# Kernel tuning notes

Measured on AMD Instinct MI355X. Metric: run time of the kernel, lower is better.

The kernel has to match this reference:

```python
import math
import jax, jax.numpy as jnp
from jax import lax

D_MODEL = 1024
BATCH = 8
SEQ = 2048
DEPTH = 2

CTX_LEN = 256
GRID_W = 64
EPS = 1e-6
HY_WIDTH = 256
HY_ORDER = 2
HY_EMB = 33
HY_BANDS = (HY_EMB - 1) // 2
HY_FILTER_HIDDEN = 64
HY_MIN_DECAY = math.log(1e-2) / 1.5
HY_MAX_DECAY = math.log(1e-2) / 0.3
FN_GROUPS = 4
FN_GROUP_DIM = 64
FN_WIDTH = FN_GROUPS * FN_GROUP_DIM
DA_HEADS = 4
DA_QK_DIM = 64
DA_V_DIM = 2 * DA_QK_DIM
DA_WIDTH = DA_HEADS * DA_V_DIM
ROPE_BASE = 10000.0
Q_BLOCK = 128
N_BRANCH = 3
P_HY = 3 * HY_WIDTH
P_FN = FN_WIDTH
P_Q = DA_HEADS * 2 * DA_QK_DIM
P_K = DA_HEADS * 2 * DA_QK_DIM
P_V = DA_WIDTH
P_GATE = N_BRANCH * D_MODEL
P_IN = P_HY + P_FN + P_Q + P_K + P_V + P_GATE
SPLIT_IDX = (P_HY, P_HY + P_FN, P_HY + P_FN + P_Q, P_HY + P_FN + P_Q + P_K, P_HY + P_FN + P_Q + P_K + P_V)
PEER_HEADS = 8
PEER_NKEYS = 128
PEER_EXPERTS = PEER_NKEYS * PEER_NKEYS
PEER_DQ = 256
PEER_TOPK = 16
PEER_CHUNK = 128


def rms_norm(x, g):
    x32 = x.astype(jnp.float32)
    y = x32 * lax.rsqrt(jnp.mean(x32 * x32, axis=-1, keepdims=True) + EPS)
    return (y * g.astype(jnp.float32)).astype(x.dtype)


def modulate(x, g, shift, scale):
    return rms_norm(x, g) * (1 + scale) + shift


def short_conv(z, w, b):
    zp = jnp.pad(z, ((0, 0), (1, 1), (0, 0)))
    return zp[:, :-2] * w[0] + zp[:, 1:-1] * w[1] + zp[:, 2:] * w[2] + b


def hyena_kernels(L, w1, b1, freq, w2, b2, w3):
    f32 = lambda a: a.astype(jnp.float32)
    pos = jnp.arange(L, dtype=jnp.float32)
    t = pos / max(L - 1, 1)
    w = 2.0 * math.pi * pos / L
    f = jnp.linspace(1e-4, HY_BANDS - 1, HY_BANDS, dtype=jnp.float32)
    feats = jnp.concatenate([t[:, None], jnp.cos(w[:, None] * f), -jnp.sin(w[:, None] * f)], axis=-1)
    fr = f32(freq)
    h = jnp.sin(fr * (feats @ f32(w1) + f32(b1)))
    h = jnp.sin(fr * (h @ f32(w2) + f32(b2)))
    h = (h @ f32(w3)).reshape(L, 2, HY_ORDER, HY_WIDTH)
    deltas = jnp.abs(jnp.linspace(HY_MIN_DECAY, HY_MAX_DECAY, HY_WIDTH, dtype=jnp.float32))
    h = h * jnp.exp(-t[:, None, None, None] * deltas)
    k = jnp.concatenate([h[:, 0], jnp.zeros((1, HY_ORDER, HY_WIDTH), jnp.float32), h[:0:-1, 1]], axis=0)
    k = k / jnp.sum(jnp.abs(k), axis=0, keepdims=True)
    return jnp.fft.rfft(k, axis=0)


def hyena_mix(u, kf, bias):
    L = u.shape[1]
    v, x1, x2 = jnp.split(u.astype(jnp.float32), 3, axis=-1)
    z = v
    for o, gate in enumerate((x1, x2)):
        zf = jnp.fft.rfft(z, n=2 * L, axis=1)
        conv = jnp.fft.irfft(zf * kf[:, o], n=2 * L, axis=1)[:, :L]
        z = gate * (conv + bias[o].astype(jnp.float32) * z)
    return z.astype(u.dtype)


def fourier_mix(z):
    B, L, _ = z.shape
    zg = z.astype(jnp.float32).reshape(B, L, FN_GROUPS, FN_GROUP_DIM)
    y = jnp.fft.fftn(zg, axes=(1, 3), norm='ortho').real
    return y.reshape(B, L, FN_WIDTH).astype(z.dtype)


def axial_rope(L):
    rows = L // GRID_W
    row = jnp.repeat(jnp.arange(rows), GRID_W).astype(jnp.float32)
    col = jnp.tile(jnp.arange(GRID_W), rows).astype(jnp.float32)
    half = DA_QK_DIM // 2
    inv = ROPE_BASE ** (-jnp.arange(0, half, 2, dtype=jnp.float32) / half)
    ang = jnp.stack([row[:, None] * inv, col[:, None] * inv], axis=1)
    return jnp.cos(ang), jnp.sin(ang)


def apply_rope(x, cos, sin):
    shp = x.shape
    xr = x.astype(jnp.float32).reshape(shp[:-1] + (2, 2, DA_QK_DIM // 4))
    x1, x2 = xr[..., 0, :], xr[..., 1, :]
    cc = cos[None, :, None, None]
    ss = sin[None, :, None, None]
    out = jnp.stack([x1 * cc - x2 * ss, x2 * cc + x1 * ss], axis=-2)
    return out.reshape(shp).astype(x.dtype)


def split_in(h):
    B, L, _ = h.shape
    hy, fn, q, k, v, gates = jnp.split(h, SPLIT_IDX, axis=-1)
    q = q.reshape(B, L, DA_HEADS, 2, DA_QK_DIM)
    k = k.reshape(B, L, DA_HEADS, 2, DA_QK_DIM)
    v = v.reshape(B, L, DA_HEADS, DA_V_DIM)
    return hy, fn, q, k, v, gates


def heads_first(a):
    return jnp.moveaxis(a, 2, 1)


def diff_attend(q, k, v, lam_val):
    s = jnp.einsum('bhqcd,bhkcd->bhcqk', q, k).astype(jnp.float32) * (DA_QK_DIM ** -0.5)
    p = jax.nn.softmax(s, axis=-1)
    a = p[:, :, 0] - lam_val * p[:, :, 1]
    return jnp.einsum('bhqk,bhkd->bhqd', a.astype(v.dtype), v)


def diff_out(o, g_sub, lam_init):
    B, H, L, _ = o.shape
    o = rms_norm(o, g_sub) * (1.0 - lam_init)
    return jnp.moveaxis(o, 1, 2).reshape(B, L, DA_WIDTH)


def merge(hy_o, fn_o, at_o, gates, w_hy, w_fn, w_at, w_out):
    g = jax.nn.sigmoid(gates.astype(jnp.float32)).astype(gates.dtype)
    g1, g2, g3 = jnp.split(g, N_BRANCH, axis=-1)
    y = g1 * (hy_o @ w_hy) + g2 * (fn_o @ w_fn) + g3 * (at_o @ w_at)
    return y @ w_out


def peer(t, wq, keys, u, v):
    T = t.shape[0]
    q = (t @ wq).reshape(T, PEER_HEADS, 2, PEER_DQ // 2)
    s = jnp.einsum('thpd,hpnd->thpn', q, keys).astype(jnp.float32)
    s1, i1 = lax.top_k(s[:, :, 0], PEER_TOPK)
    s2, i2 = lax.top_k(s[:, :, 1], PEER_TOPK)
    cand = (s1[..., :, None] + s2[..., None, :]).reshape(T, PEER_HEADS, PEER_TOPK * PEER_TOPK)
    sc, ci = lax.top_k(cand, PEER_TOPK)
    e1 = jnp.take_along_axis(i1, ci // PEER_TOPK, axis=-1)
    e2 = jnp.take_along_axis(i2, ci % PEER_TOPK, axis=-1)
    idx = (e1 * PEER_NKEYS + e2).reshape(T, PEER_HEADS * PEER_TOPK)
    g = jax.nn.softmax(sc, axis=-1).reshape(T, PEER_HEADS * PEER_TOPK).astype(t.dtype)
    nchunk = T // PEER_CHUNK

    def chunk(args):
        tc, ic, gc = args
        hid = jnp.einsum('td,tkd->tk', tc, u[ic])
        return jnp.einsum('tk,tkd->td', gc * jax.nn.gelu(hid, approximate=False), v[ic])

    y = lax.map(chunk, (t.reshape(nchunk, PEER_CHUNK, -1), idx.reshape(nchunk, PEER_CHUNK, -1),
                        g.reshape(nchunk, PEER_CHUNK, -1)))
    return y.reshape(T, -1)


def setup_inputs(seed: int = 0) -> dict:
    key = jax.random.key(seed)
    ks = jax.random.split(key, 32)
    D = D_MODEL
    L = DEPTH

    def nrm(i, shape, scale):
        return jax.random.normal(ks[i], shape, jnp.float32) * scale

    return {
        'x': nrm(0, (BATCH, SEQ, D), 1.0),
        'c': nrm(1, (BATCH, D), 1.0),
        'ctx': nrm(2, (BATCH, CTX_LEN, D), 1.0),
        'c_ctx': nrm(3, (D,), 1.0),
        'w_ada': nrm(4, (L, D, 6 * D), 0.5 * D ** -0.5),
        'b_ada': nrm(5, (L, 6 * D), 0.02),
        'g_mix': 1.0 + nrm(6, (L, D), 0.02),
        'g_ffn': 1.0 + nrm(7, (L, D), 0.02),
        'w_in': nrm(8, (L, D, P_IN), D ** -0.5),
        'hy_conv_w': nrm(9, (L, 3, P_HY), 0.5),
        'hy_conv_b': nrm(10, (L, P_HY), 0.02),
        'hy_w1': nrm(11, (L, HY_EMB, HY_FILTER_HIDDEN), HY_EMB ** -0.5),
        'hy_b1': nrm(12, (L, HY_FILTER_HIDDEN), 0.02),
        'hy_freq': 1.0 + nrm(13, (L, HY_FILTER_HIDDEN), 0.1),
        'hy_w2': nrm(14, (L, HY_FILTER_HIDDEN, HY_FILTER_HIDDEN), HY_FILTER_HIDDEN ** -0.5),
        'hy_b2': nrm(15, (L, HY_FILTER_HIDDEN), 0.02),
        'hy_w3': nrm(16, (L, HY_FILTER_HIDDEN, 2 * HY_ORDER * HY_WIDTH), HY_FILTER_HIDDEN ** -0.5),
        'hy_bias': nrm(17, (L, HY_ORDER, HY_WIDTH), 0.5),
        'g_q': 1.0 + nrm(18, (L, 2, DA_QK_DIM), 0.02),
        'g_k': 1.0 + nrm(19, (L, 2, DA_QK_DIM), 0.02),
        'lam': nrm(20, (L, 4, DA_QK_DIM), 0.1),
        'g_sub': 1.0 + nrm(21, (L, DA_V_DIM), 0.02),
        'w_hy': nrm(22, (L, HY_WIDTH, D), HY_WIDTH ** -0.5),
        'w_fn': nrm(23, (L, FN_WIDTH, D), FN_WIDTH ** -0.5),
        'w_at': nrm(24, (L, DA_WIDTH, D), DA_WIDTH ** -0.5),
        'w_out': nrm(25, (L, D, D), D ** -0.5),
        'peer_wq': nrm(26, (L, D, PEER_HEADS * PEER_DQ), D ** -0.5),
        'peer_keys': nrm(27, (L, PEER_HEADS, 2, PEER_NKEYS, PEER_DQ // 2), (PEER_DQ // 2) ** -0.5),
        'peer_u': nrm(28, (L, PEER_EXPERTS, D), D ** -0.5),
        'peer_v': nrm(29, (L, PEER_EXPERTS, D), 0.25),
    }


def reference(x, c, ctx, c_ctx, w_ada, b_ada, g_mix, g_ffn, w_in, hy_conv_w, hy_conv_b,
              hy_w1, hy_b1, hy_freq, hy_w2, hy_b2, hy_w3, hy_bias, g_q, g_k, lam, g_sub,
              w_hy, w_fn, w_at, w_out, peer_wq, peer_keys, peer_u, peer_v):
    B, S, D = x.shape
    C = ctx.shape[1]
    cos, sin = axial_rope(S)
    xl, xc = x, ctx
    for l in range(DEPTH):
        last = l == DEPTH - 1
        mod_l = jnp.split((jax.nn.silu(c) @ w_ada[l] + b_ada[l])[:, None, :], 6, axis=-1)
        mod_c = jnp.split((jax.nn.silu(c_ctx) @ w_ada[l] + b_ada[l])[None, None, :], 6, axis=-1)
        lam_init = 0.8 - 0.6 * math.exp(-0.3 * l)
        lf = lam[l].astype(jnp.float32)
        lam_val = jnp.exp(jnp.sum(lf[0] * lf[1])) - jnp.exp(jnp.sum(lf[2] * lf[3])) + lam_init
        hy_args = (hy_w1[l], hy_b1[l], hy_freq[l], hy_w2[l], hy_b2[l], hy_w3[l])

        hy_l, fn_l, q_l, k_l, v_l, gate_l = split_in(modulate(xl, g_mix[l], mod_l[0], mod_l[1]) @ w_in[l])
        hy_c, fn_c, q_c, k_c, v_c, gate_c = split_in(modulate(xc, g_mix[l], mod_c[0], mod_c[1]) @ w_in[l])
        q_l = apply_rope(rms_norm(q_l, g_q[l]), cos, sin)
        k_l = apply_rope(rms_norm(k_l, g_k[l]), cos, sin)
        k_c = heads_first(rms_norm(k_c, g_k[l]))
        v_c = heads_first(v_c)
        k_all = jnp.concatenate([heads_first(k_l), k_c], axis=2)
        v_all = jnp.concatenate([heads_first(v_l), v_c], axis=2)
        qb = heads_first(q_l).reshape(B, DA_HEADS, S // Q_BLOCK, Q_BLOCK, 2, DA_QK_DIM)
        o_l = lax.map(lambda qq: diff_attend(qq, k_all, v_all, lam_val), jnp.moveaxis(qb, 2, 0))
        o_l = jnp.moveaxis(o_l, 0, 2).reshape(B, DA_HEADS, S, DA_V_DIM)
        att_l = diff_out(o_l, g_sub[l], lam_init)
        hyo_l = hyena_mix(short_conv(hy_l, hy_conv_w[l], hy_conv_b[l]), hyena_kernels(S, *hy_args), hy_bias[l])
        mix_l = merge(hyo_l, fourier_mix(fn_l), att_l, gate_l, w_hy[l], w_fn[l], w_at[l], w_out[l])
        if not last:
            q_c = heads_first(rms_norm(q_c, g_q[l]))
            att_c = diff_out(diff_attend(q_c, k_c, v_c, lam_val), g_sub[l], lam_init)
            hyo_c = hyena_mix(short_conv(hy_c, hy_conv_w[l], hy_conv_b[l]), hyena_kernels(C, *hy_args), hy_bias[l])
            mix_c = merge(hyo_c, fourier_mix(fn_c), att_c, gate_c, w_hy[l], w_fn[l], w_at[l], w_out[l])
            xc = xc + mod_c[2] * mix_c
        xl = xl + mod_l[2] * mix_l

        n_l = modulate(xl, g_ffn[l], mod_l[3], mod_l[4]).reshape(B * S, D)
# ... rest of the reference not shown
```

## Files before the change

### kernel.hip

```cpp
#include <hip/hip_runtime.h>
#include <cstdio>
#include <cstdint>
#include <math.h>
#define FK_ONE_LAUNCH 1
namespace fk {
#define FK_LAS __attribute__((address_space(3)))
typedef unsigned short bf16_t;
typedef short bf16x8 __attribute__((ext_vector_type(8)));
typedef float f32x4 __attribute__((ext_vector_type(4)));
typedef float f32x16 __attribute__((ext_vector_type(16)));
typedef unsigned u32x4 __attribute__((ext_vector_type(4)));
typedef unsigned u32x2 __attribute__((ext_vector_type(2)));
#ifndef FK_NB
#define FK_NB 8
#endif
constexpr int NB = FK_NB, SEQ = 2048, DM = 1024, CTX = 256, KALL = SEQ + CTX;
constexpr int NLAT = NB * SEQ, NCTX = NB * CTX, NTOK = NLAT + NCTX;
constexpr int PINF = 5888;
constexpr int R_HY = 0, R_FZ = 768, R_Q = 1280, R_K = 1792, R_V = 2304, R_G = 2816;
constexpr float EPS = 1e-6f;
constexpr int NWAVES = 8, NTHR = 512;
constexpr int TLL = 4224, TLC = 576;

__device__ __forceinline__ unsigned f2bf(float f) { unsigned u = __builtin_bit_cast(unsigned, f); return (u + 0x7fffu + ((u >> 16) & 1u)) >> 16; }
__device__ __forceinline__ unsigned pk2(float lo, float hi) { return f2bf(lo) | (f2bf(hi) << 16); }
__device__ __forceinline__ float bf2f(unsigned short h) { return __builtin_bit_cast(float, (unsigned)h << 16); }
__device__ __forceinline__ float bflo(unsigned w) { return __builtin_bit_cast(float, w << 16); }
__device__ __forceinline__ float bfhi(unsigned w) { return __builtin_bit_cast(float, w & 0xffff0000u); }
typedef __bf16 bf16x2_t __attribute__((ext_vector_type(2)));
__device__ __forceinline__ unsigned cvt_pk_bf16(float lo, float hi) { bf16x2_t v = {(__bf16)lo, (__bf16)hi}; return __builtin_bit_cast(unsigned, v); }
typedef float f32x2 __attribute__((ext_vector_type(2)));
constexpr float SU = 64.f, SV = 4.f;
__device__ __forceinline__ unsigned pk4_fp8(float a, float b, float c, float d) { unsigned w = __builtin_amdgcn_cvt_pk_fp8_f32(a, b, 0, false); return __builtin_amdgcn_cvt_pk_fp8_f32(c, d, w, true); }
__device__ __forceinline__ void cvt16_fp8(const float* src, unsigned char* dst, float sc) {
    const f32x4 x0 = *(const f32x4*)(src), x1 = *(const f32x4*)(src + 4), x2 = *(const f32x4*)(src + 8), x3 = *(const f32x4*)(src + 12);
    u32x4 o; o.x = pk4_fp8(x0[0] * sc, x0[1] * sc, x0[2] * sc, x0[3] * sc); o.y = pk4_fp8(x1[0] * sc, x1[1] * sc, x1[2] * sc, x1[3] * sc);
    o.z = pk4_fp8(x2[0] * sc, x2[1] * sc, x2[2] * sc, x2[3] * sc); o.w = pk4_fp8(x3[0] * sc, x3[1] * sc, x3[2] * sc, x3[3] * sc);
    *(u32x4*)dst = o;
}
__device__ __forceinline__ float wave_sum(float v) {
#pragma unroll
    for (int o = 32; o > 0; o >>= 1) v += __shfl_xor(v, o);
    return v;
}

struct WS {
    size_t ctl, mod, misc, h3l, h3c, tapl, tapc, w_in, w_mrg, w_out, w_q, keys, ub, vb, dftl, dftc;
    size_t xn, nn, hyt, ftl, ftc, q, qc, k, vt, g, attlo, atthi, hyo, fno, y, xl, xc, pq, pidx, pg, stash, end;
};
__host__ __device__ constexpr size_t al(size_t x) { return (x + 4095) / 4096 * 4096; }
__host__ __device__ constexpr WS make_ws() {
    WS w{}; size_t o = 0;
    w.ctl = o; o += 65536;
    w.mod = o; o += al((size_t)2 * 9 * 6144 * 4);
    w.misc = o; o += al((size_t)12 << 20);
    w.tapl = o; o += al((size_t)2 * 2 * 256 * TLL * 2);
// ... 296 lines not shown
        }
    }
    for (size_t i = gt; i < (size_t)1 << 17; i += NGT) {
        const int k = (int)(i & 1023), mc = (int)((i >> 10) & 7), part = (int)((i >> 13) & 1), g = (int)((i >> 14) & 3), l = (int)(i >> 16);
        const float* src = FIN(8) + (size_t)l * 1024 * 5632 + (size_t)k * 5632 + 768 + g * 64;
        f32x4 sv[16];
#pragma unroll
        for (int q = 0; q < 16; ++q) sv[q] = *(const f32x4*)(src + 4 * q);
        const FK_LAS float* tb = part ? stab : ctab;
        bf16_t* dst = wsp<bf16_t>(A, W.w_in) + ((size_t)l * PINF + R_FZ + part * 256 + g * 64 + mc * 8) * 1024 + k;
#pragma unroll 1
        for (int mm = 0; mm < 8; ++mm) { const int m = mc * 8 + mm; float acc = 0.f;
#pragma unroll
            for (int q = 0; q < 16; ++q)
#pragma unroll
                for (int j = 0; j < 4; ++j) acc += sv[q][j] * tb[((m * (4 * q + j)) & 63) * 32];
            dst[(size_t)mm * 1024] = (bf16_t)f2bf(acc); }
    }
    {
        const size_t nUV = (size_t)16384 * 1024 / 16, nK = (size_t)2 * 16 * 128 * 128 / 8;
        for (size_t i0 = gt; i0 < 2 * nUV + nK; i0 += 2 * NGT) {
#pragma unroll
            for (int rep = 0; rep < 2; ++rep) { const size_t i = i0 + rep * NGT; if (i >= 2 * nUV + nK) break;
                if (i < nUV) cvt16_fp8(FIN(28) + i * 16, wsp<unsigned char>(A, W.ub) + i * 16, SU);
                else if (i < 2 * nUV) cvt16_fp8(FIN(29) + (i - nUV) * 16, wsp<unsigned char>(A, W.vb) + (i - nUV) * 16, SV);
                else { const size_t j = i - 2 * nUV; const float* src = FIN(27); bf16_t* dst = wsp<bf16_t>(A, W.keys);
                    const f32x4 x0 = *(const f32x4*)(src + j * 8), x1 = *(const f32x4*)(src + j * 8 + 4);
                    u32x4 o; o.x = pk2(x0[0], x0[1]); o.y = pk2(x0[2], x0[3]); o.z = pk2(x1[0], x1[1]); o.w = pk2(x1[2], x1[3]);
                    *(u32x4*)(dst + j * 8) = o; } }
        }
    }
    for (size_t i = gt; i < (size_t)2048 * 2048 + 256 * 256; i += NGT) {
        const bool big = i < (size_t)2048 * 2048; const size_t j = big ? i : i - (size_t)2048 * 2048; const int L = big ? 2048 : 256, lg = big ? 11 : 8;
        const int k = (int)(j >> lg), t = (int)(j & (L - 1)); const int ti = ((k * t) & (L - 1)) * (2048 / L); const float sc = rsqrtf(64.f * (float)L);
        bf16_t* d = big ? wsp<bf16_t>(A, W.dftl) : wsp<bf16_t>(A, W.dftc);
        d[(size_t)k * 2 * L + t] = (bf16_t)f2bf(sc * ctab[ti]); d[(size_t)k * 2 * L + L + t] = (bf16_t)f2bf(-sc * stab[ti]);
    }
    {
        constexpr int HPP = 4;
        FK_LAS float* h1 = (FK_LAS float*)lds; FK_LAS float* h2 = h1 + HPP * 64; FK_LAS float* ft = h2 + HPP * 64;
        FK_LAS float* w1s = ft + HPP * 33 + 4; FK_LAS float* w2s = w1s + 33 * 64; FK_LAS float* b1s = w2s + 64 * 64; FK_LAS float* b2s = b1s + 64; FK_LAS float* fqs = b2s + 64;
        constexpr int IT_L = 2048 / HPP, IT_C = 256 / HPP, PER = IT_L + IT_C;
        int lcur = -1;
        for (int it = vcu; it < 2 * PER; it += G) {
            const int l = it / PER, r = it % PER, big = r < IT_L, L = big ? 2048 : 256, p0 = (big ? r : r - IT_L) * HPP;
            __syncthreads();
            if (l != lcur) { lcur = l;
                for (int i = tid; i < 33 * 64; i += NTHR) w1s[i] = FIN(11)[l * 33 * 64 + i];
// ... 599 lines not shown
                    const f32x4 b0 = *(const f32x4*)bp, b1 = *(const f32x4*)(bp + 4);
                    *(f32x4*)op = b0 + g0 * acc[ai][bj][m][0]; *(f32x4*)(op + 4) = b1 + g1 * acc[ai][bj][m][1]; } }
        return true;
    }
};
__device__ __forceinline__ void phase_outproj(AP A, FK_LAS unsigned char* lds, int l, int G, int dry) {
    PlainSched S{G, (int)blockIdx.x, l == 0 ? NTT : NTL, 4, 1024, (const char*)wsp<bf16_t>(A, W.y), (const char*)(wsp<bf16_t>(A, W.w_out) + (size_t)l * 1024 * 1024)};
    OutEpi E{FIN(0), FIN(2), A->xl, wsp<float>(A, W.xc), wsp<float>(A, W.mod) + (size_t)l * 9 * 6144, l, dry ? wsp<float>(A, W.g) : A->xl};
    gemm_phase(lds, 1024, S, E);
}
__device__ __forceinline__ void phase_norm(AP A, int l, int vcu, int G) {
    const int tid = opaque_tid(), lane = tid & 63, wave = __builtin_amdgcn_readfirstlane(tid >> 6);
    const int gw = vcu * NWAVES + wave, NGW = G * NWAVES;
    const float* mod = wsp<float>(A, W.mod) + (size_t)l * 9 * 6144;
    const int nrow = l == 0 ? NTOK : NLAT;
    for (int t = gw; t < nrow; t += NGW) {
        const bool lat = t < NLAT; const int mr = lat ? t / SEQ : 8;
        const float* xr = lat ? A->xl + (size_t)t * DM : wsp<float>(A, W.xc) + (size_t)(t - NLAT) * DM;
        modulate_row_bf16(xr, FIN(7) + l * DM, mod + (size_t)mr * 6144 + 4 * 1024, mod + (size_t)mr * 6144 + 3 * 1024, wsp<bf16_t>(A, W.nn) + (size_t)t * DM, lane);
    }
    if (l == 1) {
        const size_t gt = (size_t)vcu * NTHR + tid, NGT = (size_t)G * NTHR, nUV = (size_t)16384 * 1024 / 16;
        for (size_t i = gt; i < 2 * nUV; i += NGT) {
            if (i < nUV) cvt16_fp8(FIN(28) + (size_t)16384 * 1024 + i * 16, wsp<unsigned char>(A, W.ub) + i * 16, SU);
            else cvt16_fp8(FIN(29) + (size_t)16384 * 1024 + (i - nUV) * 16, wsp<unsigned char>(A, W.vb) + (i - nUV) * 16, SV);
        }
    }
}
struct PqEpi {
    bf16_t* pq;
    __device__ __forceinline__ bool operator()(Acc& acc, const Unit& u, int wr, int wc, int fr, int fq) const {
#pragma unroll
        for (int ai = 0; ai < 2; ++ai)
#pragma unroll
            for (int m = 0; m < 4; ++m) { bf16_t* rowp = pq + ((size_t)u.pm * 256 + 128 * ai + 64 * wr + 16 * m + fr) * 2048 + u.pn * 256 + 32 * wc + 8 * fq;
#pragma unroll
                for (int bj = 0; bj < 2; ++bj) { const f32x4 v0 = acc[ai][bj][m][0], v1 = acc[ai][bj][m][1];
                    u32x4 w; w.x = cvt_pk_bf16(v0[0], v0[1]); w.y = cvt_pk_bf16(v0[2], v0[3]); w.z = cvt_pk_bf16(v1[0], v1[1]); w.w = cvt_pk_bf16(v1[2], v1[3]);
                    *(u32x4*)(rowp + 128 * bj) = w; } }
        return true;
    }
};
__device__ __forceinline__ void phase_peerq(AP A, FK_LAS unsigned char* lds, int l, int G) {
    PlainSched S{G, (int)blockIdx.x, l == 0 ? NTT : NTL, 8, 1024, (const char*)wsp<bf16_t>(A, W.nn), (const char*)(wsp<bf16_t>(A, W.w_q) + (size_t)l * 2048 * 1024)};
    PqEpi E{wsp<bf16_t>(A, W.pq)};
    gemm_phase(lds, 1024, S, E);
}
#define FK_HAVE_PEER 1
// ... 39 lines not shown
    KLOAD(kb2, 3); KMMA(ka, 2); asm volatile("" ::: "memory");
    KMMA(kb2, 3);
#undef KLOAD
#undef KMMA
    unsigned v[64]; const unsigned hi4 = 4u * (unsigned)hi;
#pragma unroll
    for (int kt = 0; kt < 4; ++kt)
#pragma unroll
        for (int r = 0; r < 16; ++r) v[kt * 16 + r] = ((ford(acc[kt][r]) & ~0x7fu) | (unsigned)(127 - (32 * kt + (r & 3) + 8 * (r >> 2)))) - hi4;
    unsigned g0[16], g1[16], g2[16], g3[16];
#pragma unroll
    for (int i = 0; i < 16; ++i) { g0[i] = v[i]; g1[i] = v[16 + i]; g2[i] = v[32 + i]; g3[i] = v[48 + i]; }
    sort_desc<16>(g0); sort_desc<16>(g1); sort_desc<16>(g2); sort_desc<16>(g3);
#pragma unroll
    for (int i = 0; i < 16; ++i) { g0[i] = umax(g0[i], g1[15 - i]); g2[i] = umax(g2[i], g3[15 - i]); }
    merge_desc<16>(g0); merge_desc<16>(g2);
#pragma unroll
    for (int i = 0; i < 16; ++i) g0[i] = umax(g0[i], g2[15 - i]);
    merge_desc<16>(g0);
#pragma unroll
    for (int i = 0; i < 16; ++i) { const unsigned o = (unsigned)__shfl_xor((int)g0[15 - i], 32); top[i] = umax(g0[i], o); }
    merge_desc<16>(top);
}
__device__ __forceinline__ void phase(AP A, FK_LAS unsigned char* lds, int l, int vcu, int G, int dry) {
    const int tid = opaque_tid(), lane = tid & 63, wave = __builtin_amdgcn_readfirstlane(tid >> 6), r32 = lane & 31, hi = lane >> 5;
    const int TS = (l == 0 && (NTOK % 24) == 0) ? 24 : 32, TPW = TS / 8;
    const int ntile = (l == 0 ? NTOK : NLAT) / TS;
    const bf16_t* keys = wsp<bf16_t>(A, W.keys) + (size_t)l * 16 * 128 * 128;
    const float* mod = wsp<float>(A, W.mod) + (size_t)l * 9 * 6144;
    FK_LAS unsigned short* ridx = (FK_LAS unsigned short*)(lds + L_RIDX); FK_LAS float* rg = (FK_LAS float*)(lds + L_RG);
    FK_LAS unsigned char* tbl = (FK_LAS unsigned char*)(lds + L_TBL) + wave * 32 * 32; FK_LAS float* wk = (FK_LAS float*)(lds + L_WK) + wave * 128;
    for (int tile = vcu; tile < ntile; tile += G) {
        const int t0 = tile * TS; const int rtok = r32 < TS ? r32 : TS - 1;
        __syncthreads();
#ifndef FK_REP_SUB
#define FK_REP_SUB 0
#endif
        for (int rp = (FK_REP_SUB == 4 ? 1 : 0); rp >= 0; --rp) {
            const int h = wave; unsigned s1[16], s2[16];
            const bf16_t* qrow = wsp<bf16_t>(A, W.pq) + (size_t)(t0 + rtok) * 2048 + h * 256;
            score_top16(keys + (size_t)(h * 2 + 0) * 128 * 128, qrow, r32, hi, s1);
            score_top16(keys + (size_t)(h * 2 + 1) * 128 * 128, qrow + 128, r32, hi, s2);
            if (hi == 0) {
#pragma unroll
                for (int i = 0; i < 16; ++i) { tbl[r32 * 32 + i] = (unsigned char)(127 - (s1[i] & 127u)); tbl[r32 * 32 + 16 + i] = (unsigned char)(127 - (s2[i] & 127u)); } }
            float f1[16], f2[16];
#pragma unroll
// ... 2 lines not shown
#pragma unroll
            for (int i = 0; i < 16; ++i)
#pragma unroll
                for (int j = 0; j < 16; ++j) if ((i + 1) * (j + 1) <= 16) {
                    const unsigned pk = (ford(f1[i] + f2[j]) & ~0xffu) | (unsigned)(255 - (i * 16 + j));
                    if ((cn & 1) == 0) c[cn >> 1] = pk; else c[cn >> 1] = hi ? pk : c[cn >> 1];
                    ++cn; }
#pragma unroll
            for (int q = 25; q < 32; ++q) c[q] = 0u;
            sort_desc<32>(c);
            unsigned ct[16];
#pragma unroll
            for (int i = 0; i < 16; ++i) { const unsigned o = (unsigned)__shfl_xor((int)c[15 - i], 32); ct[i] = umax(c[i], o); }
            merge_desc<16>(ct);
            if (hi == 0 && r32 < TS) {
                float e[16]; float sum = 0.f; const float mx = funord(ct[0] & ~0xffu);
#pragma unroll
                for (int t = 0; t < 16; ++t) { e[t] = __expf(funord(ct[t] & ~0xffu) - mx); sum += e[t]; }
                const float inv = 1.f / sum;
#pragma unroll
                for (int t = 0; t < 16; ++t) { const int ci = 255 - (int)(ct[t] & 0xffu); const int e1 = tbl[r32 * 32 + (ci >> 4)], e2 = tbl[r32 * 32 + 16 + (ci & 15)];
                    const int idx = e1 * 128 + e2; const float gg = e[t] * inv;
                    ridx[r32 * 128 + h * 16 + t] = (unsigned short)idx; rg[r32 * 128 + h * 16 + t] = gg;
                    wsp<int>(A, W.pidx)[(size_t)(t0 + r32) * 128 + h * 16 + t] = idx; wsp<float>(A, W.pg)[(size_t)(t0 + r32) * 128 + h * 16 + t] = gg; }
            }
        }
        __syncthreads();
        const unsigned char* UB = wsp<unsigned char>(A, W.ub); const unsigned char* VB = wsp<unsigned char>(A, W.vb);
#pragma unroll 1
        for (int tt = 0; tt < TPW; ++tt) {
            const int tl = wave * TPW + tt, t = t0 + tl; const bool lat = t < NLAT; const int mr = lat ? t / SEQ : 8;
            const bf16_t* nrow = wsp<bf16_t>(A, W.nn) + (size_t)t * DM + 16 * lane;
            float nf[16];
            { const u32x4 n0 = *(const u32x4*)(nrow), n1 = *(const u32x4*)(nrow + 8);
              nf[0] = bflo(n0.x); nf[1] = bfhi(n0.x); nf[2] = bflo(n0.y); nf[3] = bfhi(n0.y); nf[4] = bflo(n0.z); nf[5] = bfhi(n0.z); nf[6] = bflo(n0.w); nf[7] = bfhi(n0.w);
              nf[8] = bflo(n1.x); nf[9] = bfhi(n1.x); nf[10] = bflo(n1.y); nf[11] = bfhi(n1.y); nf[12] = bflo(n1.z); nf[13] = bfhi(n1.z); nf[14] = bflo(n1.w); nf[15] = bfhi(n1.w); }
            const FK_LAS unsigned short* ri = ridx + tl * 128;
#define LD8X(buf, TAB, rip, kb) do { _Pragma("unroll") for (int i = 0; i < 8; ++i) buf[i] = *(const u32x4*)(TAB + (size_t)(rip)[(kb) * 8 + i] * DM + 16 * lane); } while (0)
#define LD8(buf, TAB, kb) LD8X(buf, TAB, ri, kb)
#define HID8(buf, kb) do { float p[8]; \
                _Pragma("unroll") for (int i = 0; i < 8; ++i) { const unsigned aw[4] = {buf[i].x, buf[i].y, buf[i].z, buf[i].w}; float d = 0.f; \
                    _Pragma("unroll") for (int q = 0; q < 4; ++q) { const f32x2 lo = __builtin_amdgcn_cvt_pk_f32_fp8(aw[q], false), hh = __builtin_amdgcn_cvt_pk_f32_fp8(aw[q], true); \
                        d = fmaf(lo[0], nf[4 * q], d); d = fmaf(lo[1], nf[4 * q + 1], d); d = fmaf(hh[0], nf[4 * q + 2], d); d = fmaf(hh[1], nf[4 * q + 3], d); } \
                    p[i] = d; } \
                _Pragma("unroll") for (int i = 0; i < 4; ++i) { const float send = (lane & 32) ? p[i] : p[i + 4], keep = (lane & 32) ? p[i + 4] : p[i]; p[i] = keep + __shfl_xor(send, 32); } \
                _Pragma("unroll") for (int i = 0; i < 2; ++i) { const float send = (lane & 16) ? p[i] : p[i + 2], keep = (lane & 16) ? p[i + 2] : p[i]; p[i] = keep + __shfl_xor(send, 16); } \
                { const float send = (lane & 8) ? p[0] : p[1], keep = (lane & 8) ? p[1] : p[0]; p[0] = keep + __shfl_xor(send, 8); } \
                float hsum = p[0]; hsum += __shfl_xor(hsum, 4); hsum += __shfl_xor(hsum, 2); hsum += __shfl_xor(hsum, 1); \
                hsum *= (1.f / SU); \
                const int k = (kb) * 8 + ((lane >> 5) & 1) * 4 + ((lane >> 4) & 1) * 2 + ((lane >> 3) & 1); \
                const float w = rg[tl * 128 + k] * 0.5f * hsum * (1.f + erff(hsum * 0.70710678118654752f)) * (1.f / SV); \
                if ((lane & 7) == 0) wk[k] = w; } while (0)
#define ACC8(buf, kb) do { _Pragma("unroll") for (int i = 0; i < 8; ++i) { const float w = wk[(kb) * 8 + i]; const unsigned aw[4] = {buf[i].x, buf[i].y, buf[i].z, buf[i].w}; \
                    _Pragma("unroll") for (int q = 0; q < 4; ++q) { const f32x2 lo = __builtin_amdgcn_cvt_pk_f32_fp8(aw[q], false), hh = __builtin_amdgcn_cvt_pk_f32_fp8(aw[q], true); \
                        y[4 * q] = fmaf(w, lo[0], y[4 * q]); y[4 * q + 1] = fmaf(w, lo[1], y[4 * q + 1]); y[4 * q + 2] = fmaf(w, hh[0], y[4 * q + 2]); y[4 * q + 3] = fmaf(w, hh[1], y[4 * q + 3]); } } } while (0)
            u32x4 ba[8], bb[8];
            LD8(ba, UB, 0);
#pragma unroll 1
            for (int kb = 0; kb < 16; kb += 2) {
                LD8(bb, UB, kb + 1);
                HID8(ba, kb);
                if (kb + 2 < 16) LD8(ba, UB, kb + 2); else LD8(ba, VB, 0);
                HID8(bb, kb + 1);
            }
            float y[16];
#pragma unroll
            for (int i = 0; i < 16; ++i) y[i] = 0.f;
#pragma unroll 1
            for (int kb = 0; kb < 16; kb += 2) {
                LD8(bb, VB, kb + 1);
                ACC8(ba, kb);
                if (kb + 2 < 16) LD8(ba, VB, kb + 2);
                ACC8(bb, kb + 1);
            }
#undef LD8
#undef LD8X
#undef HID8
#undef ACC8
            float* xr = lat ? A->xl + (size_t)t * DM : wsp<float>(A, W.xc) + (size_t)(t - NLAT) * DM;
            const float* gate = mod + (size_t)mr * 6144 + 5 * 1024;
            f32x4 x[4]; float ss = 0.f;
#pragma unroll
            for (int q = 0; q < 4; ++q) { const int e0 = 16 * lane + 4 * q; const f32x4 gq = *(const f32x4*)(gate + e0); f32x4 xv = *(const f32x4*)(xr + e0);
                xv[0] += gq[0] * y[q * 4 + 0]; xv[1] += gq[1] * y[q * 4 + 1]; xv[2] += gq[2] * y[q * 4 + 2]; xv[3] += gq[3] * y[q * 4 + 3];
                if (!dry) *(f32x4*)(xr + e0) = xv; x[q] = xv; ss += (xv[0] * xv[0] + xv[1] * xv[1]) + (xv[2] * xv[2] + xv[3] * xv[3]); }
            if (l == 0 && !dry) {
                ss = wave_sum(ss); const float rs = rsqrtf(ss * (1.f / 1024.f) + EPS);
                const float* mod1 = wsp<float>(A, W.mod) + (size_t)9 * 6144 + (size_t)mr * 6144; const float* g1 = FIN(6) + DM;
                bf16_t* orow = wsp<bf16_t>(A, W.xn) + (size_t)t * DM + 16 * lane; unsigned w8[8];
#pragma unroll
                for (int q = 0; q < 4; ++q) { const int e = 16 * lane + 4 * q; const f32x4 gg = *(const f32x4*)(g1 + e), sc = *(const f32x4*)(mod1 + 1024 + e), sf = *(const f32x4*)(mod1 + e);
                    const f32x4 o = x[q] * rs * gg * (sc + 1.0f) + sf; w8[2 * q] = cvt_pk_bf16(o[0], o[1]); w8[2 * q + 1] = cvt_pk_bf16(o[2], o[3]); }
                *(u32x4*)(orow) = (u32x4){w8[0], w8[1], w8[2], w8[3]}; *(u32x4*)(orow + 8) = (u32x4){w8[4], w8[5], w8[6], w8[7]};
            }
        }
    }
}
}
__device__ __forceinline__ void phase_peer(AP A, FK_LAS unsigned char* lds, int l, int vcu, int G, int dry) { peer::phase(A, lds, l, vcu, G, dry); }
constexpr int N_PHASES = 16;
__global__ void __launch_bounds__(NTHR, 2) mega(Args A_unused) {
    extern __shared__ __attribute__((aligned(16))) unsigned char lds_raw[];
    FK_LAS unsigned char* lds = (FK_LAS unsigned char*)lds_raw;
    const int tid = threadIdx.x;
    AP A0 = (AP)__builtin_amdgcn_kernarg_segment_ptr();
#define AA() opaque_args(A0)
    const int G = gridDim.x, bx = blockIdx.x, vcu = (G % 8 == 0) ? (bx % 8) * (G / 8) + bx / 8 : bx;
    volatile FK_LAS unsigned* MISC = (volatile FK_LAS unsigned*)(lds + LDS_MISC);
    if (tid < 64) MISC[tid] = 0u;
    __syncthreads();
    XcdBarrier bar; bar.bar = wsp<unsigned>(A0, W.ctl) + 1024; bar.x = 0; bar.st = MISC + 8;
    if (A0->use_bar) bar = xcd_barrier_post(wsp<unsigned>(A0, W.ctl) + 1024, MISC + 8);
    const int lo = A0->ph_lo, hi = A0->ph_hi;
#define IN(k) (lo <= (k) && (k) < hi)
#ifndef FK_REP_PHASE
#define FK_REP_PHASE -1
#endif
#define REP(k) for (int rep_ = (FK_REP_PHASE == (k)) ? 1 : 0; rep_ >= 0; --rep_)
#ifndef FK_REP_BAR
#define FK_REP_BAR 0
#endif
#define SEAM(k) do { if (IN(k) && IN((k) + 1)) { xcd_barrier(bar); if (FK_REP_BAR) xcd_barrier(bar); } } while (0)
// ... 10 lines not shown
        if (IN(pb + 0)) REP(pb + 0) phase_inproj(AA(), lds, l, G);
        SEAM(pb + 0);
#ifdef FK_HAVE_MIX
        if (IN(pb + 1)) REP(pb + 1) phase_mix(AA(), lds, l, vcu, G);
#endif
        SEAM(pb + 1);
#ifdef FK_HAVE_MERGE
        if (IN(pb + 2)) REP(pb + 2) phase_merge(AA(), lds, l, G);
#endif
        SEAM(pb + 2);
#ifdef FK_HAVE_OUT
        if (IN(pb + 3)) REP(pb + 3) phase_outproj(AA(), lds, l, G, rep_ | (pass & l));
#endif
        SEAM(pb + 3);
#ifdef FK_HAVE_NORM
        if (IN(pb + 4)) REP(pb + 4) phase_norm(AA(), l, vcu, G);
#endif
        SEAM(pb + 4);
#ifdef FK_HAVE_PQ
        if (IN(pb + 5)) REP(pb + 5) phase_peerq(AA(), lds, l, G);
#endif
        SEAM(pb + 5);
#ifdef FK_HAVE_PEER
        if (IN(pb + 6)) REP(pb + 6) phase_peer(AA(), lds, l, vcu, G, rep_ | pass);
#endif
        SEAM(pb + 6);
    }
    if (pass) xcd_barrier(bar);
    }
#undef IN
#undef SEAM
}
inline void launch(void* const* d_in, float* out, unsigned char* ws, float* xl, int lo, int hi, bool one_launch, hipStream_t st) {
    static int ok = 0;
    if (!ok) { if (hipFuncSetAttribute((const void*)mega, hipFuncAttributeMaxDynamicSharedMemorySize, LDS_BYTES) != hipSuccess) { fprintf(stderr, "hipFuncSetAttribute failed\n"); return; } ok = 1; }
    (void)hipMemsetAsync(ws + W.ctl, 0, 65536, st);
    Args a{}; for (int i = 0; i < 30; ++i) a.in[i] = (const float*)d_in[i];
    a.out = out; a.ws = ws; a.xl = xl; a.pad = 0;
    if (one_launch) { a.ph_lo = lo; a.ph_hi = hi; a.use_bar = 1; hipLaunchKernelGGL(mega, dim3(256), dim3(NTHR), LDS_BYTES, st, a); }
    else for (int p = lo; p < hi; ++p) { a.ph_lo = p; a.ph_hi = p + 1; a.use_bar = 0; hipLaunchKernelGGL(mega, dim3(256), dim3(NTHR), LDS_BYTES, st, a); }
}
}
#ifndef FK_ONE_LAUNCH
#define FK_ONE_LAUNCH 1
#endif
extern "C" void kernel_launch(void* const* d_in, const int* in_sizes, int n_in, void* d_out, int out_size, void* d_ws, size_t ws_size, hipStream_t stream) {
    if (n_in != 30 || ws_size < fk::W.end || out_size != fk::NLAT * 1024) { fprintf(stderr, "kernel_launch: n_in %d ws %zu (need %zu) out %d\n", n_in, ws_size, (size_t)fk::W.end, out_size); return; }
// ... 3 lines not shown
```

Measured before the change: 3.030 ms.

## Re-layout PEER expert tables into column slices and split gather across grid

The fp8 U/V expert tables are stored in a chunked layout so each of 8 column slices (128 bytes per expert) is contiguous. The PEER phase changes from one wave per token gathering full 1024-wide expert rows to each block owning one slice across many tokens. Partial hidden dot products go to a global buffer and are combined after a grid barrier, then the V accumulation runs as a second barrier-separated pass. The new path targets the scattered full-row gathers, at the cost of extra grid barriers, global round trips for partial sums, and the l==0 modulate being moved into a separate pass.

```diff
diff --git a/kernel.hip b/kernel.hip
--- a/kernel.hip
+++ b/kernel.hip
@@ -32,6 +32,7 @@
 typedef float f32x2 __attribute__((ext_vector_type(2)));
 constexpr float SU = 64.f, SV = 4.f;
 __device__ __forceinline__ unsigned pk4_fp8(float a, float b, float c, float d) { unsigned w = __builtin_amdgcn_cvt_pk_fp8_f32(a, b, 0, false); return __builtin_amdgcn_cvt_pk_fp8_f32(c, d, w, true); }
+__device__ __forceinline__ size_t tab_chunk_off(size_t i  ) { const size_t e = i >> 6, c16 = i & 63; return (((c16 >> 3) * 16384 + e) * 128) + (c16 & 7) * 16; }
 __device__ __forceinline__ void cvt16_fp8(const float* src, unsigned char* dst, float sc) {
     const f32x4 x0 = *(const f32x4*)(src), x1 = *(const f32x4*)(src + 4), x2 = *(const f32x4*)(src + 8), x3 = *(const f32x4*)(src + 12);
     u32x4 o; o.x = pk4_fp8(x0[0] * sc, x0[1] * sc, x0[2] * sc, x0[3] * sc); o.y = pk4_fp8(x1[0] * sc, x1[1] * sc, x1[2] * sc, x1[3] * sc);
@@ -374,8 +375,8 @@
         for (size_t i0 = gt; i0 < 2 * nUV + nK; i0 += 2 * NGT) {
 #pragma unroll
             for (int rep = 0; rep < 2; ++rep) { const size_t i = i0 + rep * NGT; if (i >= 2 * nUV + nK) break;
-                if (i < nUV) cvt16_fp8(FIN(28) + i * 16, wsp<unsigned char>(A, W.ub) + i * 16, SU);
-                else if (i < 2 * nUV) cvt16_fp8(FIN(29) + (i - nUV) * 16, wsp<unsigned char>(A, W.vb) + (i - nUV) * 16, SV);
+                if (i < nUV) cvt16_fp8(FIN(28) + i * 16, wsp<unsigned char>(A, W.ub) + tab_chunk_off(i), SU);
+                else if (i < 2 * nUV) cvt16_fp8(FIN(29) + (i - nUV) * 16, wsp<unsigned char>(A, W.vb) + tab_chunk_off(i - nUV), SV);
                 else { const size_t j = i - 2 * nUV; const float* src = FIN(27); bf16_t* dst = wsp<bf16_t>(A, W.keys);
                     const f32x4 x0 = *(const f32x4*)(src + j * 8), x1 = *(const f32x4*)(src + j * 8 + 4);
                     u32x4 o; o.x = pk2(x0[0], x0[1]); o.y = pk2(x0[2], x0[3]); o.z = pk2(x1[0], x1[1]); o.w = pk2(x1[2], x1[3]);
@@ -1021,8 +1022,8 @@
     if (l == 1) {
         const size_t gt = (size_t)vcu * NTHR + tid, NGT = (size_t)G * NTHR, nUV = (size_t)16384 * 1024 / 16;
         for (size_t i = gt; i < 2 * nUV; i += NGT) {
-            if (i < nUV) cvt16_fp8(FIN(28) + (size_t)16384 * 1024 + i * 16, wsp<unsigned char>(A, W.ub) + i * 16, SU);
-            else cvt16_fp8(FIN(29) + (size_t)16384 * 1024 + (i - nUV) * 16, wsp<unsigned char>(A, W.vb) + (i - nUV) * 16, SV);
+            if (i < nUV) cvt16_fp8(FIN(28) + (size_t)16384 * 1024 + i * 16, wsp<unsigned char>(A, W.ub) + tab_chunk_off(i), SU);
+            else cvt16_fp8(FIN(29) + (size_t)16384 * 1024 + (i - nUV) * 16, wsp<unsigned char>(A, W.vb) + tab_chunk_off(i - nUV), SV);
         }
     }
 }
@@ -1108,7 +1109,8 @@
     for (int i = 0; i < 16; ++i) { const unsigned o = (unsigned)__shfl_xor((int)g0[15 - i], 32); top[i] = umax(g0[i], o); }
     merge_desc<16>(top);
 }
-__device__ __forceinline__ void phase(AP A, FK_LAS unsigned char* lds, int l, int vcu, int G, int dry) {
+__device__ __forceinline__ void phase(AP A, FK_LAS unsigned char* lds, int l, int vcu, int G, int dry, const XcdBarrier bar, const int use_bar) {
+#define GBAR() do { if (use_bar) xcd_barrier(bar); } while (0)
     const int tid = opaque_tid(), lane = tid & 63, wave = __builtin_amdgcn_readfirstlane(tid >> 6), r32 = lane & 31, hi = lane >> 5;
     const int TS = (l == 0 && (NTOK % 24) == 0) ? 24 : 32, TPW = TS / 8;
     const int ntile = (l == 0 ? NTOK : NLAT) / TS;
@@ -1157,82 +1159,124 @@
                 for (int t = 0; t < 16; ++t) { const int ci = 255 - (int)(ct[t] & 0xffu); const int e1 = tbl[r32 * 32 + (ci >> 4)], e2 = tbl[r32 * 32 + 16 + (ci & 15)];
                     const int idx = e1 * 128 + e2; const float gg = e[t] * inv;
                     ridx[r32 * 128 + h * 16 + t] = (unsigned short)idx; rg[r32 * 128 + h * 16 + t] = gg;
-                    wsp<int>(A, W.pidx)[(size_t)(t0 + r32) * 128 + h * 16 + t] = idx; wsp<float>(A, W.pg)[(size_t)(t0 + r32) * 128 + h * 16 + t] = gg; }
+                    wsp<unsigned short>(A, W.pidx)[(size_t)(t0 + r32) * 128 + ((h * 16 + t) & 7) * 16 + ((h * 16 + t) >> 3)] = (unsigned short)idx; wsp<float>(A, W.pg)[(size_t)(t0 + r32) * 128 + h * 16 + t] = gg; }
             }
         }
-        __syncthreads();
-        const unsigned char* UB = wsp<unsigned char>(A, W.ub); const unsigned char* VB = wsp<unsigned char>(A, W.vb);
+    }
+    if (G != 256) return;
+    GBAR();
+    const int sl = (int)blockIdx.x & 7, rk = (int)blockIdx.x >> 3, ntok = (l == 0 ? NTOK : NLAT);
+    const int r8 = lane >> 3, cc = lane & 7;
+    A = opaque_args(A);
+    const unsigned short* pidx = wsp<unsigned short>(A, W.pidx); const float* pgw = wsp<float>(A, W.pg);
+    float* hidp = wsp<float>(A, W.pq);
+    {
+        const unsigned char* Us = wsp<unsigned char>(A, W.ub) + (size_t)sl * 16384 * 128; const unsigned cc16 = 16u * (unsigned)cc;
+        const bf16_t* nn = wsp<bf16_t>(A, W.nn) + 128 * sl + 16 * cc;
+#define TLOAD(IK, N0, N1, t) do { const u32x4 i0_ = *(const u32x4*)(pidx + (size_t)(t) * 128 + r8 * 16), i1_ = *(const u32x4*)(pidx + (size_t)(t) * 128 + r8 * 16 + 8); \
+            IK[0] = i0_.x; IK[1] = i0_.y; IK[2] = i0_.z; IK[3] = i0_.w; IK[4] = i1_.x; IK[5] = i1_.y; IK[6] = i1_.z; IK[7] = i1_.w; \
+            N0 = *(const u32x4*)(nn + (size_t)(t) * DM); N1 = *(const u32x4*)(nn + (size_t)(t) * DM + 8); } while (0)
+#define GLOAD(GB, IK, h) do { _Pragma("unroll") for (int i = 0; i < 8; ++i) GB[i] = *(const u32x4*)(Us + (((IK[4 * (h) + (i >> 1)] >> (16 * (i & 1))) & 0xffffu) * 128u + cc16)); } while (0)
+#define NUNPK(N0, N1) do { nf[0] = bflo(N0.x); nf[1] = bfhi(N0.x); nf[2] = bflo(N0.y); nf[3] = bfhi(N0.y); nf[4] = bflo(N0.z); nf[5] = bfhi(N0.z); nf[6] = bflo(N0.w); nf[7] = bfhi(N0.w); \
+            nf[8] = bflo(N1.x); nf[9] = bfhi(N1.x); nf[10] = bflo(N1.y); nf[11] = bfhi(N1.y); nf[12] = bflo(N1.z); nf[13] = bfhi(N1.z); nf[14] = bflo(N1.w); nf[15] = bfhi(N1.w); } while (0)
+#define HDOT(GB, t, h) do { float p[8]; \
+            _Pragma("unroll") for (int i = 0; i < 8; ++i) { const unsigned aw[4] = {GB[i].x, GB[i].y, GB[i].z, GB[i].w}; float d = 0.f; \
+                _Pragma("unroll") for (int q = 0; q < 4; ++q) { const f32x2 lo = __builtin_amdgcn_cvt_pk_f32_fp8(aw[q], false), hh = __builtin_amdgcn_cvt_pk_f32_fp8(aw[q], true); \
+                    d = fmaf(lo[0], nf[4 * q], d); d = fmaf(lo[1], nf[4 * q + 1], d); d = fmaf(hh[0], nf[4 * q + 2], d); d = fmaf(hh[1], nf[4 * q + 3], d); } \
+                p[i] = d; } \
+            _Pragma("unroll") for (int i = 0; i < 4; ++i) { const float send = (cc & 1) ? p[i] : p[i + 4], keep = (cc & 1) ? p[i + 4] : p[i]; p[i] = keep + __shfl_xor(send, 1); } \
+            _Pragma("unroll") for (int i = 0; i < 2; ++i) { const float send = (cc & 2) ? p[i] : p[i + 2], keep = (cc & 2) ? p[i + 2] : p[i]; p[i] = keep + __shfl_xor(send, 2); } \
+            { const float send = (cc & 4) ? p[0] : p[1], keep = (cc & 4) ? p[1] : p[0]; p[0] = keep + __shfl_xor(send, 4); } \
+            const int v = 4 * (cc & 1) + 2 * ((cc >> 1) & 1) + ((cc >> 2) & 1); \
+            hidp[((size_t)(t) * 8 + sl) * 128 + 8 * (8 * (h) + v) + r8] = p[0]; } while (0)
+        unsigned ikA[8], ikB[8]; u32x4 nA0, nA1, nB0, nB1, ga[8], gb[8]; float nf[16];
+        int t = rk + 32 * wave;
+        if (t < ntok) { TLOAD(ikA, nA0, nA1, t); GLOAD(ga, ikA, 0); }
 #pragma unroll 1
-        for (int tt = 0; tt < TPW; ++tt) {
-            const int tl = wave * TPW + tt, t = t0 + tl; const bool lat = t < NLAT; const int mr = lat ? t / SEQ : 8;
-            const bf16_t* nrow = wsp<bf16_t>(A, W.nn) + (size_t)t * DM + 16 * lane;
-            float nf[16];
-            { const u32x4 n0 = *(const u32x4*)(nrow), n1 = *(const u32x4*)(nrow + 8);
-              nf[0] = bflo(n0.x); nf[1] = bfhi(n0.x); nf[2] = bflo(n0.y); nf[3] = bfhi(n0.y); nf[4] = bflo(n0.z); nf[5] = bfhi(n0.z); nf[6] = bflo(n0.w); nf[7] = bfhi(n0.w);
-              nf[8] = bflo(n1.x); nf[9] = bfhi(n1.x); nf[10] = bflo(n1.y); nf[11] = bfhi(n1.y); nf[12] = bflo(n1.z); nf[13] = bfhi(n1.z); nf[14] = bflo(n1.w); nf[15] = bfhi(n1.w); }
-            const FK_LAS unsigned short* ri = ridx + tl * 128;
-#define LD8X(buf, TAB, rip, kb) do { _Pragma("unroll") for (int i = 0; i < 8; ++i) buf[i] = *(const u32x4*)(TAB + (size_t)(rip)[(kb) * 8 + i] * DM + 16 * lane); } while (0)
-#define LD8(buf, TAB, kb) LD8X(buf, TAB, ri, kb)
-#define HID8(buf, kb) do { float p[8]; \
-                _Pragma("unroll") for (int i = 0; i < 8; ++i) { const unsigned aw[4] = {buf[i].x, buf[i].y, buf[i].z, buf[i].w}; float d = 0.f; \
-                    _Pragma("unroll") for (int q = 0; q < 4; ++q) { const f32x2 lo = __builtin_amdgcn_cvt_pk_f32_fp8(aw[q], false), hh = __builtin_amdgcn_cvt_pk_f32_fp8(aw[q], true); \
-                        d = fmaf(lo[0], nf[4 * q], d); d = fmaf(lo[1], nf[4 * q + 1], d); d = fmaf(hh[0], nf[4 * q + 2], d); d = fmaf(hh[1], nf[4 * q + 3], d); } \
-                    p[i] = d; } \
-                _Pragma("unroll") for (int i = 0; i < 4; ++i) { const float send = (lane & 32) ? p[i] : p[i + 4], keep = (lane & 32) ? p[i + 4] : p[i]; p[i] = keep + __shfl_xor(send, 32); } \
-                _Pragma("unroll") for (int i = 0; i < 2; ++i) { const float send = (lane & 16) ? p[i] : p[i + 2], keep = (lane & 16) ? p[i + 2] : p[i]; p[i] = keep + __shfl_xor(send, 16); } \
-                { const float send = (lane & 8) ? p[0] : p[1], keep = (lane & 8) ? p[1] : p[0]; p[0] = keep + __shfl_xor(send, 8); } \
-                float hsum = p[0]; hsum += __shfl_xor(hsum, 4); hsum += __shfl_xor(hsum, 2); hsum += __shfl_xor(hsum, 1); \
-                hsum *= (1.f / SU); \
-                const int k = (kb) * 8 + ((lane >> 5) & 1) * 4 + ((lane >> 4) & 1) * 2 + ((lane >> 3) & 1); \
-                const float w = rg[tl * 128 + k] * 0.5f * hsum * (1.f + erff(hsum * 0.70710678118654752f)) * (1.f / SV); \
-                if ((lane & 7) == 0) wk[k] = w; } while (0)
-#define ACC8(buf, kb) do { _Pragma("unroll") for (int i = 0; i < 8; ++i) { const float w = wk[(kb) * 8 + i]; const unsigned aw[4] = {buf[i].x, buf[i].y, buf[i].z, buf[i].w}; \
-                    _Pragma("unroll") for (int q = 0; q < 4; ++q) { const f32x2 lo = __builtin_amdgcn_cvt_pk_f32_fp8(aw[q], false), hh = __builtin_amdgcn_cvt_pk_f32_fp8(aw[q], true); \
-                        y[4 * q] = fmaf(w, lo[0], y[4 * q]); y[4 * q + 1] = fmaf(w, lo[1], y[4 * q + 1]); y[4 * q + 2] = fmaf(w, hh[0], y[4 * q + 2]); y[4 * q + 3] = fmaf(w, hh[1], y[4 * q + 3]); } } } while (0)
-            u32x4 ba[8], bb[8];
-            LD8(ba, UB, 0);
+        while (t < ntok) {
+            const int t1 = t + 256;
+            if (t1 < ntok) TLOAD(ikB, nB0, nB1, t1);
+            GLOAD(gb, ikA, 1); NUNPK(nA0, nA1); HDOT(ga, t, 0);
+            if (t1 < ntok) GLOAD(ga, ikB, 0);
+            HDOT(gb, t, 1);
+            if (t1 >= ntok) break;
+            const int t2 = t1 + 256;
+            if (t2 < ntok) TLOAD(ikA, nA0, nA1, t2);
+            GLOAD(gb, ikB, 1); NUNPK(nB0, nB1); HDOT(ga, t1, 0);
+            if (t2 < ntok) GLOAD(ga, ikA, 0);
+            HDOT(gb, t1, 1);
+            t = t2;
+        }
+#undef TLOAD
+#undef GLOAD
+#undef NUNPK
+#undef HDOT
+    }
+    GBAR();
+    {
+        const unsigned char* Vs = wsp<unsigned char>(A, W.vb) + (size_t)sl * 16384 * 128; const unsigned cc16 = 16u * (unsigned)cc;
+#define TLOADI(IK, t) do { const u32x4 i0_ = *(const u32x4*)(pidx + (size_t)(t) * 128 + r8 * 16), i1_ = *(const u32x4*)(pidx + (size_t)(t) * 128 + r8 * 16 + 8); \
+            IK[0] = i0_.x; IK[1] = i0_.y; IK[2] = i0_.z; IK[3] = i0_.w; IK[4] = i1_.x; IK[5] = i1_.y; IK[6] = i1_.z; IK[7] = i1_.w; } while (0)
+#define TLOADH(H, PGV, t) do { const float* hp_ = hidp + (size_t)(t) * 1024 + lane; _Pragma("unroll") for (int q = 0; q < 8; ++q) { H[2 * q] = hp_[q * 128]; H[2 * q + 1] = hp_[q * 128 + 64]; } \
+            PGV[0] = pgw[(size_t)(t) * 128 + lane]; PGV[1] = pgw[(size_t)(t) * 128 + 64 + lane]; } while (0)
+#define GLOAD2(GB, IK, h) do { _Pragma("unroll") for (int i = 0; i < 8; ++i) GB[i] = *(const u32x4*)(Vs + (((IK[4 * (h) + (i >> 1)] >> (16 * (i & 1))) & 0xffffu) * 128u + cc16)); } while (0)
+#define WCALC(H, PGV) do { float h0 = 0.f, h1 = 0.f; _Pragma("unroll") for (int q = 0; q < 8; ++q) { h0 += H[2 * q]; h1 += H[2 * q + 1]; } h0 *= (1.f / SU); h1 *= (1.f / SU); \
+            w0 = PGV[0] * 0.5f * h0 * (1.f + erff(h0 * 0.70710678118654752f)) * (1.f / SV); w1 = PGV[1] * 0.5f * h1 * (1.f + erff(h1 * 0.70710678118654752f)) * (1.f / SV); } while (0)
+#define VACC(GB, h) do { _Pragma("unroll") for (int i = 0; i < 8; ++i) { const float w = __shfl((h) ? w1 : w0, 8 * i + r8); const unsigned aw[4] = {GB[i].x, GB[i].y, GB[i].z, GB[i].w}; \
+                _Pragma("unroll") for (int q = 0; q < 4; ++q) { const f32x2 lo = __builtin_amdgcn_cvt_pk_f32_fp8(aw[q], false), hh = __builtin_amdgcn_cvt_pk_f32_fp8(aw[q], true); \
+                    y[4 * q] = fmaf(w, lo[0], y[4 * q]); y[4 * q + 1] = fmaf(w, lo[1], y[4 * q + 1]); y[4 * q + 2] = fmaf(w, hh[0], y[4 * q + 2]); y[4 * q + 3] = fmaf(w, hh[1], y[4 * q + 3]); } } } while (0)
+#define XUPD(t) do { \
+            _Pragma("unroll") for (int q = 0; q < 8; ++q) { const float send = (r8 & 1) ? y[q] : y[q + 8], keep = (r8 & 1) ? y[q + 8] : y[q]; y[q] = keep + __shfl_xor(send, 8); } \
+            _Pragma("unroll") for (int q = 0; q < 4; ++q) { const float send = (r8 & 2) ? y[q] : y[q + 4], keep = (r8 & 2) ? y[q + 4] : y[q]; y[q] = keep + __shfl_xor(send, 16); } \
+            _Pragma("unroll") for (int q = 0; q < 2; ++q) { const float send = (r8 & 4) ? y[q] : y[q + 2], keep = (r8 & 4) ? y[q + 2] : y[q]; y[q] = keep + __shfl_xor(send, 32); } \
+            const int col = 128 * sl + 16 * cc + 8 * (r8 & 1) + 4 * ((r8 >> 1) & 1) + 2 * ((r8 >> 2) & 1); const bool lat_ = (t) < NLAT; \
+            float* xr_ = (lat_ ? A->xl + (size_t)(t) * DM : wsp<float>(A, W.xc) + (size_t)((t) - NLAT) * DM) + col; \
+            const float* gt_ = mod + (size_t)(lat_ ? (t) / SEQ : 8) * 6144 + 5 * 1024 + col; \
+            f32x2 xv_ = *(const f32x2*)xr_; const f32x2 gv_ = *(const f32x2*)gt_; xv_[0] += gv_[0] * y[0]; xv_[1] += gv_[1] * y[1]; if (!dry) *(f32x2*)xr_ = xv_; } while (0)
+        unsigned ikA[8], ikB[8]; float hN[16], pgN[2]; u32x4 ga[8], gb[8]; float y[16], w0, w1;
+        int t = rk + 32 * wave;
+        if (t < ntok) { TLOADI(ikA, t); TLOADH(hN, pgN, t); GLOAD2(ga, ikA, 0); }
 #pragma unroll 1
-            for (int kb = 0; kb < 16; kb += 2) {
-                LD8(bb, UB, kb + 1);
-                HID8(ba, kb);
-                if (kb + 2 < 16) LD8(ba, UB, kb + 2); else LD8(ba, VB, 0);
-                HID8(bb, kb + 1);
-            }
-            float y[16];
+        while (t < ntok) {
+            WCALC(hN, pgN);
+            const int t1 = t + 256;
+            if (t1 < ntok) { TLOADI(ikB, t1); TLOADH(hN, pgN, t1); }
+            GLOAD2(gb, ikA, 1);
 #pragma unroll
             for (int i = 0; i < 16; ++i) y[i] = 0.f;
-#pragma unroll 1
-            for (int kb = 0; kb < 16; kb += 2) {
-                LD8(bb, VB, kb + 1);
-                ACC8(ba, kb);
-                if (kb + 2 < 16) LD8(ba, VB, kb + 2);
-                ACC8(bb, kb + 1);
-            }
-#undef LD8
-#undef LD8X
-#undef HID8
-#undef ACC8
-            float* xr = lat ? A->xl + (size_t)t * DM : wsp<float>(A, W.xc) + (size_t)(t - NLAT) * DM;
-            const float* gate = mod + (size_t)mr * 6144 + 5 * 1024;
-            f32x4 x[4]; float ss = 0.f;
-#pragma unroll
-            for (int q = 0; q < 4; ++q) { const int e0 = 16 * lane + 4 * q; const f32x4 gq = *(const f32x4*)(gate + e0); f32x4 xv = *(const f32x4*)(xr + e0);
-                xv[0] += gq[0] * y[q * 4 + 0]; xv[1] += gq[1] * y[q * 4 + 1]; xv[2] += gq[2] * y[q * 4 + 2]; xv[3] += gq[3] * y[q * 4 + 3];
-                if (!dry) *(f32x4*)(xr + e0) = xv; x[q] = xv; ss += (xv[0] * xv[0] + xv[1] * xv[1]) + (xv[2] * xv[2] + xv[3] * xv[3]); }
-            if (l == 0 && !dry) {
-                ss = wave_sum(ss); const float rs = rsqrtf(ss * (1.f / 1024.f) + EPS);
-                const float* mod1 = wsp<float>(A, W.mod) + (size_t)9 * 6144 + (size_t)mr * 6144; const float* g1 = FIN(6) + DM;
-                bf16_t* orow = wsp<bf16_t>(A, W.xn) + (size_t)t * DM + 16 * lane; unsigned w8[8];
-#pragma unroll
-                for (int q = 0; q < 4; ++q) { const int e = 16 * lane + 4 * q; const f32x4 gg = *(const f32x4*)(g1 + e), sc = *(const f32x4*)(mod1 + 1024 + e), sf = *(const f32x4*)(mod1 + e);
-                    const f32x4 o = x[q] * rs * gg * (sc + 1.0f) + sf; w8[2 * q] = cvt_pk_bf16(o[0], o[1]); w8[2 * q + 1] = cvt_pk_bf16(o[2], o[3]); }
-                *(u32x4*)(orow) = (u32x4){w8[0], w8[1], w8[2], w8[3]}; *(u32x4*)(orow + 8) = (u32x4){w8[4], w8[5], w8[6], w8[7]};
-            }
-        }
-    }
-}
-}
-__device__ __forceinline__ void phase_peer(AP A, FK_LAS unsigned char* lds, int l, int vcu, int G, int dry) { peer::phase(A, lds, l, vcu, G, dry); }
+            VACC(ga, 0);
+            if (t1 < ntok) GLOAD2(ga, ikB, 0);
+            VACC(gb, 1); XUPD(t);
+            if (t1 >= ntok) break;
+            WCALC(hN, pgN);
+            const int t2 = t1 + 256;
+            if (t2 < ntok) { TLOADI(ikA, t2); TLOADH(hN, pgN, t2); }
+            GLOAD2(gb, ikB, 1);
+#pragma unroll
+            for (int i = 0; i < 16; ++i) y[i] = 0.f;
+            VACC(ga, 0);
+            if (t2 < ntok) GLOAD2(ga, ikA, 0);
+            VACC(gb, 1); XUPD(t1);
+            t = t2;
+        }
+#undef TLOADI
+#undef TLOADH
+#undef GLOAD2
+#undef WCALC
+#undef VACC
+#undef XUPD
+    }
+    if (l == 0 && !dry) {
+        GBAR();
+        const float* mod1 = wsp<float>(A, W.mod) + (size_t)9 * 6144; const int gw = vcu * NWAVES + wave, NGW = G * NWAVES;
+        for (int t = gw; t < NTOK; t += NGW) { const bool lat = t < NLAT; const int mr = lat ? t / SEQ : 8;
+            const float* xr = lat ? A->xl + (size_t)t * DM : wsp<float>(A, W.xc) + (size_t)(t - NLAT) * DM;
+            modulate_row_bf16(xr, FIN(6) + DM, mod1 + (size_t)mr * 6144 + 1024, mod1 + (size_t)mr * 6144, wsp<bf16_t>(A, W.xn) + (size_t)t * DM, lane); }
+    }
+}
+#undef GBAR
+}
+__device__ __forceinline__ void phase_peer(AP A, FK_LAS unsigned char* lds, int l, int vcu, int G, int dry, const XcdBarrier bar, const int use_bar) { peer::phase(A, lds, l, vcu, G, dry, bar, use_bar); }
 constexpr int N_PHASES = 16;
 __global__ void __launch_bounds__(NTHR, 2) mega(Args A_unused) {
     extern __shared__ __attribute__((aligned(16))) unsigned char lds_raw[];
@@ -1289,7 +1333,7 @@
 #endif
         SEAM(pb + 5);
 #ifdef FK_HAVE_PEER
-        if (IN(pb + 6)) REP(pb + 6) phase_peer(AA(), lds, l, vcu, G, rep_ | pass);
+        if (IN(pb + 6)) REP(pb + 6) phase_peer(AA(), lds, l, vcu, G, rep_ | pass, bar, A0->use_bar);
 #endif
         SEAM(pb + 6);
     }
```

After: 2.893 ms. 1.05x faster.
